# Kernel tuning notes

Hardware: AMD Instinct MI355X
Metric: run time of the kernel (lower is better)

The kernel has to match this reference:

```python
import math
import jax, jax.numpy as jnp
from jax import lax
import numpy as np

D_MODEL = 2048
BATCH = 2
SEQ = 4096
DEPTH = 1
DEC_BATCH = 128
DEC_SEQ = 4
PAST_LEN = 16384

N_META = 16
WINDOW = 128
BLOCK = 128
A_HEADS = 16
A_KV_HEADS = 4
A_GROUP = A_HEADS // A_KV_HEADS
A_HEAD_DIM = 64
A_ROT_DIM = A_HEAD_DIM // 4
A_ROPE_THETA = 500000.0
A_WIDTH = A_HEADS * A_HEAD_DIM
A_KV_WIDTH = A_KV_HEADS * A_HEAD_DIM
R_HEADS = 8
R_KEY_DIM = 128
R_VAL_DIM = 256
R_QK_WIDTH = R_HEADS * R_KEY_DIM
R_V_WIDTH = R_HEADS * R_VAL_DIM
R_ROPE_THETA = 10000.0
R_CHUNK = 128
EPS = 1e-6
GN_EPS = 1e-5
NEG_INF = -1e30
SPLITS = (A_WIDTH, A_KV_WIDTH, A_KV_WIDTH, A_WIDTH, R_QK_WIDTH, R_QK_WIDTH, R_V_WIDTH, R_V_WIDTH, D_MODEL, D_MODEL)
SPLIT_POINTS = tuple(int(s) for s in np.cumsum(SPLITS)[:-1])
IN_WIDTH = sum(SPLITS)


def rms_norm(x, g):
    xf = x.astype(jnp.float32)
    y = xf * lax.rsqrt(jnp.mean(xf * xf, axis=-1, keepdims=True) + EPS) * g.astype(jnp.float32)
    return y.astype(x.dtype)


def rope(x, pos, rot_dim, theta):
    half = rot_dim // 2
    inv = jnp.exp(-math.log(theta) * 2.0 * jnp.arange(half, dtype=jnp.float32) / rot_dim)
    ang = pos.astype(jnp.float32)[:, None] * inv[None, :]
    cos = jnp.cos(ang)[:, None, :]
    sin = jnp.sin(ang)[:, None, :]
    xf = x[..., :rot_dim].astype(jnp.float32)
    x1, x2 = xf[..., :half], xf[..., half:]
    rot = jnp.concatenate([x1 * cos - x2 * sin, x2 * cos + x1 * sin], axis=-1).astype(x.dtype)
    return jnp.concatenate([rot, x[..., rot_dim:]], axis=-1)


def layer_inputs(h, pos, norm_g, w_in, q_g, k_g):
    b, t = h.shape[0], h.shape[1]
    u = jnp.einsum('btd,de->bte', rms_norm(h, norm_g), w_in)
    qa, ka, va, za, qr, kr, vr, zr, ga, gr = jnp.split(u, SPLIT_POINTS, axis=-1)
    qa = rope(rms_norm(qa.reshape(b, t, A_HEADS, A_HEAD_DIM), q_g), pos, A_ROT_DIM, A_ROPE_THETA)
    qa = qa.reshape(b, t, A_KV_HEADS, A_GROUP, A_HEAD_DIM)
    ka = rope(rms_norm(ka.reshape(b, t, A_KV_HEADS, A_HEAD_DIM), k_g), pos, A_ROT_DIM, A_ROPE_THETA)
    va = va.reshape(b, t, A_KV_HEADS, A_HEAD_DIM)
    qr = rope(qr.reshape(b, t, R_HEADS, R_KEY_DIM), pos, R_KEY_DIM, R_ROPE_THETA).astype(jnp.float32)
    kr = (rope(kr.reshape(b, t, R_HEADS, R_KEY_DIM), pos, R_KEY_DIM, R_ROPE_THETA).astype(jnp.float32)
          * (R_KEY_DIM ** -0.5))
    vr = vr.reshape(b, t, R_HEADS, R_VAL_DIM).astype(jnp.float32)
    return (qa, ka, va), (qr, kr, vr), (za, zr, ga, gr)


def sink_attend(q, k, v, mask, sink):
    s = jnp.einsum('...qhgd,...khd->...hgqk', q, k).astype(jnp.float32) * (A_HEAD_DIM ** -0.5)
    s = jnp.where(mask, s, NEG_INF)
    sk = sink.astype(jnp.float32)[:, :, None, None]
    m = jnp.maximum(jnp.max(s, axis=-1, keepdims=True), sk)
    p = jnp.exp(s - m)
    p = p / (jnp.sum(p, axis=-1, keepdims=True) + jnp.exp(sk - m))
    o = jnp.einsum('...hgqk,...khd->...qhgd', p.astype(v.dtype), v)
    return o.reshape(o.shape[:-3] + (A_WIDTH,))


def retention_chunk(S, q, k, v, lg):
    S = S.astype(jnp.float32)
    c = q.shape[1]
    idx = jnp.arange(c, dtype=jnp.float32)
    rel = idx[:, None] - idx[None, :]
    decay = jnp.where(rel >= 0, jnp.exp(jnp.maximum(rel, 0.0)[None] * lg[:, None, None]), 0.0)
    inner = jnp.einsum('bihd,bjhd->bhij', q, k) * decay
    o = jnp.einsum('bhij,bjhe->bihe', inner, v)
    o = o + jnp.einsum('bihd,bhde->bihe', q, S) * jnp.exp((idx[:, None] + 1.0) * lg[None, :])[..., None]
    wk = jnp.exp((c - 1.0 - idx)[:, None] * lg[None, :])
    S_new = jnp.exp(c * lg)[:, None, None] * S + jnp.einsum('bjhd,bjhe->bhde', k * wk[..., None], v)
    return o, S_new


def retention_scan(S0, q, k, v, lg):
    b, t, h = q.shape[0], q.shape[1], q.shape[2]
    n = t // R_CHUNK

    def to_chunks(a):
        return a.reshape(b, n, R_CHUNK, h, a.shape[-1]).swapaxes(0, 1)

    def step(S, qkv):
        o, S = retention_chunk(S, qkv[0], qkv[1], qkv[2], lg)
        return S, o

    S, o = lax.scan(step, S0, (to_chunks(q), to_chunks(k), to_chunks(v)))
    return o.swapaxes(0, 1).reshape(b, t, h, R_VAL_DIM), S


def merge_out(o_a, o_r, gates, gn_g, gn_b, w_pa, w_pr, w_o):
    za, zr, ga, gr = gates
    mu = jnp.mean(o_r, axis=-1, keepdims=True)
    var = jnp.mean(jnp.square(o_r - mu), axis=-1, keepdims=True)
    o_r = ((o_r - mu) * lax.rsqrt(var + GN_EPS)).reshape(o_r.shape[:-2] + (R_V_WIDTH,))
    o_r = (o_r * gn_g.astype(jnp.float32) + gn_b.astype(jnp.float32)).astype(zr.dtype)
    y_a = (o_a * jax.nn.silu(za)) @ w_pa
    y_r = (o_r * jax.nn.silu(zr)) @ w_pr
    return (jax.nn.sigmoid(ga) * y_a + jax.nn.sigmoid(gr) * y_r) @ w_o


def setup_inputs(seed: int = 0) -> dict:
    key = jax.random.key(seed)
    ks = jax.random.split(key, 18)
    win_buf = min(WINDOW, PAST_LEN)
    f = jnp.float32
    nrm = jax.random.normal
    return {
        "x_prompt": nrm(ks[0], (BATCH, SEQ, D_MODEL), f),
        "x_sample": nrm(ks[1], (DEC_BATCH, DEC_SEQ, D_MODEL), f),
        "cache_win_k": nrm(ks[2], (DEPTH, DEC_BATCH, win_buf, A_KV_HEADS, A_HEAD_DIM), f),
        "cache_win_v": nrm(ks[3], (DEPTH, DEC_BATCH, win_buf, A_KV_HEADS, A_HEAD_DIM), f),
        "state_ret": 0.5 * nrm(ks[4], (DEPTH, DEC_BATCH, R_HEADS, R_KEY_DIM, R_VAL_DIM), f),
        "meta_tokens": nrm(ks[5], (N_META, D_MODEL), f),
        "norm_gain": 1.0 + 0.02 * nrm(ks[6], (DEPTH, D_MODEL), f),
        "w_in": nrm(ks[7], (DEPTH, D_MODEL, IN_WIDTH), f) * D_MODEL ** -0.5,
        "q_norm_gain": 1.0 + 0.02 * nrm(ks[8], (DEPTH, A_HEAD_DIM), f),
        "k_norm_gain": 1.0 + 0.02 * nrm(ks[9], (DEPTH, A_HEAD_DIM), f),
        "attn_sinks": 0.5 * nrm(ks[10], (DEPTH, A_HEADS), f),
        "ret_gn_gain": 1.0 + 0.02 * nrm(ks[11], (DEPTH, R_V_WIDTH), f),
        "ret_gn_bias": 0.02 * nrm(ks[12], (DEPTH, R_V_WIDTH), f),
        "w_branch_attn": nrm(ks[13], (DEPTH, A_WIDTH, D_MODEL), f) * A_WIDTH ** -0.5,
        "w_branch_ret": nrm(ks[14], (DEPTH, R_V_WIDTH, D_MODEL), f) * R_V_WIDTH ** -0.5,
        "w_out": nrm(ks[15], (DEPTH, D_MODEL, D_MODEL), f) * D_MODEL ** -0.5,
    }


def reference(x_prompt, x_sample, cache_win_k, cache_win_v, state_ret, meta_tokens, norm_gain, w_in,
              q_norm_gain, k_norm_gain, attn_sinks, ret_gn_gain, ret_gn_bias, w_branch_attn,
              w_branch_ret, w_out):
    lg = jnp.asarray(np.log(1.0 - np.exp(np.linspace(np.log(1.0 / 32), np.log(1.0 / 512), R_HEADS)))
                     .astype(np.float32))
    b_p, t_p = x_prompt.shape[0], x_prompt.shape[1]
    b_s, t_s = x_sample.shape[0], x_sample.shape[1]
    win_buf = cache_win_k.shape[2]
    nb = t_p // BLOCK

    pos_m = jnp.arange(N_META)
    pos_p = N_META + jnp.arange(t_p)
    pos_s = PAST_LEN + jnp.arange(t_s)

    mask_m = jnp.tril(jnp.ones((N_META, N_META), bool))
    qi = jnp.arange(BLOCK)[:, None]
    kj = jnp.arange(2 * BLOCK)[None, :] - BLOCK
    band = (kj <= qi) & (kj > qi - WINDOW)
    band = band[None] & ((jnp.arange(nb)[:, None, None] * BLOCK + kj[None]) >= 0)
    mask_p = jnp.concatenate([jnp.ones((nb, BLOCK, N_META), bool), band], axis=-1)[None, :, None, None]
    kpos = jnp.concatenate([PAST_LEN - win_buf + jnp.arange(win_buf), pos_s])
    band_s = ((kpos[None] <= pos_s[:, None]) & (kpos[None] > pos_s[:, None] - WINDOW)
              & (kpos[None] >= N_META))
    mask_s = jnp.concatenate([jnp.ones((t_s, N_META), bool), band_s], axis=-1)

    h_m = meta_tokens[None].astype(x_prompt.dtype)
    h_p = x_prompt
    h_s = x_sample
    wk_p, wv_p, rs_p, wk_s, wv_s, rs_s = [], [], [], [], [], []
    for l in range(DEPTH):
        sink = attn_sinks[l].reshape(A_KV_HEADS, A_GROUP)
        lw = (norm_gain[l], w_in[l], q_norm_gain[l], k_norm_gain[l])
        mw = (ret_gn_gain[l], ret_gn_bias[l], w_branch_attn[l], w_branch_ret[l], w_out[l])

        (qm, km, vm), (rqm, rkm, rvm), gm = layer_inputs(h_m, pos_m, *lw)
        o_am = sink_attend(qm, km, vm, mask_m, sink)
        o_rm, S_m = retention_chunk(jnp.zeros((1, R_HEADS, R_KEY_DIM, R_VAL_DIM), jnp.float32),
                                    rqm, rkm, rvm, lg)
        h_m_next = h_m + merge_out(o_am, o_rm, gm, *mw)

        (qp, kp, vp), (rqp, rkp, rvp), gp = layer_inputs(h_p, pos_p, *lw)
        qb = qp.reshape(b_p, nb, BLOCK, A_KV_HEADS, A_GROUP, A_HEAD_DIM)
        kb = kp.reshape(b_p, nb, BLOCK, A_KV_HEADS, A_HEAD_DIM)
        vb = vp.reshape(b_p, nb, BLOCK, A_KV_HEADS, A_HEAD_DIM)
        shp = (b_p, nb, N_META, A_KV_HEADS, A_HEAD_DIM)
        k_all = jnp.concatenate([jnp.broadcast_to(km[:, None], shp).astype(kb.dtype),
                                 jnp.concatenate([jnp.zeros_like(kb[:, :1]), kb[:, :-1]], axis=1), kb], axis=2)
        v_all = jnp.concatenate([jnp.broadcast_to(vm[:, None], shp).astype(vb.dtype),
                                 jnp.concatenate([jnp.zeros_like(vb[:, :1]), vb[:, :-1]], axis=1), vb], axis=2)
        o_ap = sink_attend(qb, k_all, v_all, mask_p, sink).reshape(b_p, t_p, A_WIDTH)
        S0 = jnp.broadcast_to(S_m, (b_p, R_HEADS, R_KEY_DIM, R_VAL_DIM))
        o_rp, S_p = retention_scan(S0, rqp, rkp, rvp, lg)
        h_p = h_p + merge_out(o_ap, o_rp, gp, *mw)
        wk_p.append(kp[:, -win_buf:])
        wv_p.append(vp[:, -win_buf:])
        rs_p.append(S_p)

        (qs, ks_, vs), (rqs, rks, rvs), gs = layer_inputs(h_s, pos_s, *lw)
        kw = jnp.concatenate([cache_win_k[l].astype(ks_.dtype), ks_], axis=1)
        vw = jnp.concatenate([cache_win_v[l].astype(vs.dtype), vs], axis=1)
        shs = (b_s, N_META, A_KV_HEADS, A_HEAD_DIM)
        k_all_s = jnp.concatenate([jnp.broadcast_to(km[0], shs).astype(kw.dtype), kw], axis=1)
        v_all_s = jnp.concatenate([jnp.broadcast_to(vm[0], shs).astype(vw.dtype), vw], axis=1)
        o_as = sink_attend(qs, k_all_s, v_all_s, mask_s, sink)
        o_rs, S_s = retention_chunk(state_ret[l], rqs, rks, rvs, lg)
        h_s = h_s + merge_out(o_as, o_rs, gs, *mw)
        wk_s.append(kw[:, -win_buf:])
        wv_s.append(vw[:, -win_buf:])
        rs_s.append(S_s)

        h_m = h_m_next

    win_k_prompt = jnp.stack(wk_p)
    win_v_prompt = jnp.stack(wv_p)
    ret_prompt = jnp.stack(rs_p)
    win_k_sample = jnp.stack(wk_s)
    win_v_sample = jnp.stack(wv_s)
    ret_sample = jnp.stack(rs_s)
    return (h_p, h_s, win_k_prompt, win_v_prompt, ret_prompt, win_k_sample, win_v_sample, ret_sample)
```

## Files before the change

### kernel.hip

```cpp
#include <hip/hip_runtime.h>
#include <hip/hip_cooperative_groups.h>
#include <cstdio>
namespace cg = cooperative_groups;

#define LAS __attribute__((address_space(3)))
typedef unsigned short bf16_t;
typedef short bf16x8 __attribute__((ext_vector_type(8)));
typedef short bf16x4 __attribute__((ext_vector_type(4)));
typedef float f32x4 __attribute__((ext_vector_type(4)));
typedef float f32x2 __attribute__((ext_vector_type(2)));
typedef unsigned u32x4 __attribute__((ext_vector_type(4)));
typedef unsigned u32x2 __attribute__((ext_vector_type(2)));

constexpr int DM = 2048, NIN = 12800, MROWS = 8960, MR2 = 8704, TOKP = 8192, ROW_S = 8192, ROW_M = 8704;
constexpr int C_QA = 0, C_KA = 1024, C_VA = 1280, C_ZA = 1536, C_QR = 2560, C_KR = 3584, C_VR = 4608, C_ZR = 6656, C_GA = 8704, C_GR = 10752;
constexpr int UTP = 8960;
constexpr int UT_VA = 0, UT_KR = 256, UT_VR = 1280;
constexpr int TABP = 4128;
constexpr int KCAT = 3072;
constexpr size_t OFF_XN = 0, OFF_WINT = 36700160, OFF_ACAT = 0, OFF_MRG = 53477376;
constexpr size_t OFF_WCAT = 89128960, OFF_WO = OFF_WCAT + 12582912, OFF_U = OFF_WO + 8388608, OFF_UT = OFF_U + 229376000;
constexpr size_t OFF_UCT = OFF_UT + 59637760, OFF_SMT = OFF_UCT + 67108864, OFF_SPT = OFF_SMT + 1048576, OFF_TAB = OFF_SPT + 33554432;
constexpr size_t OFF_COSA = OFF_TAB, OFF_SINA = OFF_COSA + 132096, OFF_COSR = OFF_SINA + 132096, OFF_SINR = OFF_COSR + 1056768;
constexpr size_t OFF_COSRT = OFF_SINR + 1056768, OFF_SINRT = OFF_COSRT + 1056768, WS_END = OFF_SINRT + 1056768;
// ... 231 lines not shown
        for (int q = 0; q < 8; ++q) {
            if (q + 1 < 8) {
#pragma unroll
                for (int k = 0; k < 4; ++k) xv[(q + 1) & 1][k] = *(const f32x4*)(Xb + GOFF(q + 1, k)); }
#pragma unroll
            for (int k = 0; k < 4; ++k) *(f32x4*)(Yb + GOFF(q, k)) = xv[q & 1][k] + acc[q >> 2][k >> 1][q & 3][k & 1];
            __builtin_amdgcn_sched_barrier(0);
        }
#undef GOFF
    }
};

__device__ __forceinline__ void wtile(const float* W, int N, bf16_t* Wt, int ldt, int koff, int k0, int n0, LAS float* sT, int tid) {
    const int r = tid >> 3, cg = (tid & 7) * 4;
    const float* src = W + (size_t)(k0 + r) * N + n0 + cg;
    f32x4 v[4];
#pragma unroll
    for (int q = 0; q < 4; ++q) v[q] = __builtin_nontemporal_load((const f32x4*)(src + q * 32));
#pragma unroll
    for (int q = 0; q < 4; ++q) { LAS float* d = sT + r * 129 + cg + q * 32; d[0] = v[q][0]; d[1] = v[q][1]; d[2] = v[q][2]; d[3] = v[q][3]; }
    __syncthreads();
    const int n = tid >> 2, k8 = (tid & 3) * 8;
#pragma unroll
    for (int hlf = 0; hlf < 2; ++hlf) { float o[8];
#pragma unroll
        for (int i = 0; i < 8; ++i) o[i] = sT[(k8 + hlf * 32 + i) * 129 + n];
        *(u32x4*)(Wt + (size_t)(n0 + n) * ldt + koff + k0 + k8 + hlf * 32) = pack8(o); }
    __syncthreads();
}
__device__ void phase0(const Params& p, LAS unsigned char* lds) {
    const int tid = threadIdx.x, lane = tid & 63, wid = tid >> 6, bid = blockIdx.x, nb = gridDim.x;
    unsigned char* ws = p.ws;
    { float* cosA = (float*)(ws + OFF_COSA); float* sinA = (float*)(ws + OFF_SINA);
      for (int e = bid * 512 + tid; e < 4116 * 8; e += nb * 512) { const int pidx = e >> 3, i = e & 7; const double pos = pidx < 4112 ? (double)pidx : (double)(16384 + pidx - 4112);
          const double inv = exp(-13.122363377404328 * (2.0 * i / 16.0)); double rev = pos * inv * 0.15915494309189535; rev -= rint(rev);
          cosA[e] = __builtin_amdgcn_cosf((float)rev); sinA[e] = __builtin_amdgcn_sinf((float)rev); }
      float* cosR = (float*)(ws + OFF_COSR); float* sinR = (float*)(ws + OFF_SINR); float* cosRT = (float*)(ws + OFF_COSRT); float* sinRT = (float*)(ws + OFF_SINRT);
      for (int e = bid * 512 + tid; e < 4116 * 64; e += nb * 512) { const int pidx = e >> 6, i = e & 63; const double pos = pidx < 4112 ? (double)pidx : (double)(16384 + pidx - 4112);
          const double inv = exp(-9.210340371976182 * (2.0 * i / 128.0)); double rev = pos * inv * 0.15915494309189535; rev -= rint(rev);
          const float c = __builtin_amdgcn_cosf((float)rev), s = __builtin_amdgcn_sinf((float)rev);
          cosR[e] = c; sinR[e] = s; cosRT[i * TABP + pidx] = c; sinRT[i * TABP + pidx] = s; } }
    { bf16_t* Xn = (bf16_t*)(ws + OFF_XN);
// ... 5 lines not shown
              for (int i = 0; i < 4; ++i) *(u32x4*)(dst + (i * 64 + lane) * 8) = (u32x4){0u, 0u, 0u, 0u};
              continue; }
          f32x4 v[8]; float ss = 0.f;
#pragma unroll
          for (int i = 0; i < 8; ++i) { v[i] = *(const f32x4*)(src + (i * 64 + lane) * 4); ss += v[i][0] * v[i][0] + v[i][1] * v[i][1] + v[i][2] * v[i][2] + v[i][3] * v[i][3]; }
#pragma unroll
          for (int o = 1; o < 64; o <<= 1) ss += __shfl_xor(ss, o);
          const float rs = rsqrtf(ss * (1.0f / 2048.0f) + 1e-6f);
#pragma unroll
          for (int i = 0; i < 8; ++i) { const f32x4 g = *(const f32x4*)(p.norm_g + (i * 64 + lane) * 4);
              u32x2 w; w.x = cvt_pk_bf16(v[i][0] * rs * g[0], v[i][1] * rs * g[1]); w.y = cvt_pk_bf16(v[i][2] * rs * g[2], v[i][3] * rs * g[3]);
              *(u32x2*)(dst + (i * 64 + lane) * 4) = w; }
      } }
    { LAS float* sT = (LAS float*)lds;
      bf16_t* WinT = (bf16_t*)(ws + OFF_WINT); bf16_t* WcatT = (bf16_t*)(ws + OFF_WCAT); bf16_t* WoT = (bf16_t*)(ws + OFF_WO);
      for (int t = bid; t < 4480; t += nb) {
          if (t < 3200) { const int kt = t / 100, ntile = t % 100; wtile(p.w_in, NIN, WinT, DM, 0, kt * 64, ntile * 128, sT, tid); }
          else if (t < 3456) { const int q = t - 3200, kt = q >> 4, ntile = q & 15; wtile(p.w_pa, DM, WcatT, KCAT, 0, kt * 64, ntile * 128, sT, tid); }
          else if (t < 3968) { const int q = t - 3456, kt = q >> 4, ntile = q & 15; wtile(p.w_pr, DM, WcatT, KCAT, 1024, kt * 64, ntile * 128, sT, tid); }
          else { const int q = t - 3968, kt = q >> 4, ntile = q & 15; wtile(p.w_o, DM, WoT, DM, 0, kt * 64, ntile * 128, sT, tid); }
      } }
}

__device__ __forceinline__ void headnorm_rope(float (&x)[64], const LAS float* gain, const float* __restrict__ cs, const float* __restrict__ sn, float scale) {
    float ss = 0.f;
#pragma unroll
    for (int d = 0; d < 64; ++d) ss += x[d] * x[d];
    const float rs = rsqrtf(ss * (1.0f / 64.0f) + 1e-6f);
#pragma unroll
    for (int d4 = 0; d4 < 16; ++d4) { const f32x4 g = *(const LAS f32x4*)(gain + d4 * 4); x[d4 * 4] *= rs * g[0]; x[d4 * 4 + 1] *= rs * g[1]; x[d4 * 4 + 2] *= rs * g[2]; x[d4 * 4 + 3] *= rs * g[3]; }
#pragma unroll
    for (int i = 0; i < 8; ++i) { const float c = cs[i], s = sn[i], x1 = x[i], x2 = x[i + 8]; x[i] = x1 * c - x2 * s; x[i + 8] = x2 * c + x1 * s; }
#pragma unroll
    for (int d = 0; d < 64; ++d) x[d] *= scale;
}
// ... 43 lines not shown
#pragma unroll
    for (int k2 = 0; k2 < NKT / 2; ++k2) {
        u32x4 pw; pw.x = cvt_pk_bf16(s[2 * k2][0], s[2 * k2][1]); pw.y = cvt_pk_bf16(s[2 * k2][2], s[2 * k2][3]); pw.z = cvt_pk_bf16(s[2 * k2 + 1][0], s[2 * k2 + 1][1]); pw.w = cvt_pk_bf16(s[2 * k2 + 1][2], s[2 * k2 + 1][3]);
        const bf16x8 pf = __builtin_bit_cast(bf16x8, pw);
#pragma unroll
        for (int dt = 0; dt < 4; ++dt) { const LAS bf16_t* vr = sVt + (dt * 16 + fr) * vp + k2 * 32 + fq * 4;
            const u32x2 lo = *(const LAS u32x2*)vr, hi = *(const LAS u32x2*)(vr + 16);
            const u32x4 vw = (u32x4){lo.x, lo.y, hi.x, hi.y};
            o[dt] = __builtin_amdgcn_mfma_f32_16x16x32_bf16(__builtin_bit_cast(bf16x8, vw), pf, o[dt], 0, 0, 0); }
    }
#pragma unroll
    for (int dt = 0; dt < 4; ++dt) o[dt] *= inv;
}

__device__ void attn_prompt_item(const Params& p, LAS unsigned char* lds, int item) {
    int tid_ = threadIdx.x; asm volatile("" : "+v"(tid_)); const int tid = tid_, lane = tid & 63, wid = tid >> 6;
    const int kvh = item & 3, blk = (item >> 2) & 31, b = item >> 7;
    const bf16_t* U = (const bf16_t*)(p.ws + OFF_U); const bf16_t* UT = (const bf16_t*)(p.ws + OFF_UT); bf16_t* Acat = (bf16_t*)(p.ws + OFF_ACAT);
    const float* cosA = (const float*)(p.ws + OFF_COSA); const float* sinA = (const float*)(p.ws + OFF_SINA);
    constexpr int QP = 72, KP = 72, VP = 296;
    LAS bf16_t* sQ = (LAS bf16_t*)lds; LAS bf16_t* sK = sQ + 512 * QP; LAS bf16_t* sVt = sK + 288 * KP; LAS float* sG = (LAS float*)(sVt + 64 * VP);
    const int tok0 = blk * 128;
    if (tid < 128) sG[tid] = tid < 64 ? p.q_g[tid] : p.k_g[tid - 64];
    __syncthreads();
    {
        const int g = tid >> 7, tok = tid & 127; const int row = b * 4096 + tok0 + tok; const int pidx = 16 + tok0 + tok;
        float x[64]; load_row64_bf16(U + (size_t)row * NIN + C_QA + (kvh * 4 + g) * 64, x);
        headnorm_rope(x, sG, cosA + pidx * 8, sinA + pidx * 8, 0.125f);
        store_row64_lds(sQ + tid * QP, x);
    }
    __builtin_amdgcn_sched_barrier(0);
    if (tid < 288) {
        float x[64];
        int row = -1, pidx = 0;
        if (tid < 16) { row = ROW_M + tid; pidx = tid; }
        else if (tid < 272) { const int tk = tok0 - 128 + (tid - 16); if (tk >= 0) { row = b * 4096 + tk; pidx = 16 + tk; } }
        if (row >= 0) { load_row64_bf16(U + (size_t)row * NIN + C_KA + kvh * 64, x); headnorm_rope(x, sG + 64, cosA + pidx * 8, sinA + pidx * 8, 1.0f); }
        else {
#pragma unroll
            for (int d = 0; d < 64; ++d) x[d] = 0.f; }
        store_row64_lds(sK + tid * KP, x);
        if (blk == 31 && tid >= 144 && tid < 272) store_row64_f32(p.out + O_WKP + ((size_t)(b * 128 + (tid - 144)) * 4 + kvh) * 64, x);
    }
    for (int c = tid; c < 64 * 37; c += 512) { const int d = c / 37, ch = c % 37; u32x4 w = (u32x4){0u, 0u, 0u, 0u};
        const bf16_t* src = UT + (size_t)(UT_VA + kvh * 64 + d) * UTP;
        if (ch < 2) w = *(const u32x4*)(src + ROW_M + ch * 8);
        else if (ch < 34) { const int tk = tok0 - 128 + (ch - 2) * 8; if (tk >= 0) w = *(const u32x4*)(src + b * 4096 + tk); }
        *(LAS u32x4*)(sVt + d * VP + ch * 8) = w; }
    if (blk == 31) for (int e = tid; e < 128 * 64; e += 512) { const int tk = e >> 6, d = e & 63;
        p.out[O_WVP + ((size_t)(b * 128 + tk) * 4 + kvh) * 64 + d] = bf2f(U[(size_t)(b * 4096 + 3968 + tk) * NIN + C_VA + kvh * 64 + d]); }
    __syncthreads();
    const int g = wid >> 1, half = wid & 1, fr = lane & 15, fq = lane >> 4;
    const float sinkv = p.sinks[kvh * 4 + g];
#pragma unroll 1
    for (int mt_ = 0; mt_ < 4; ++mt_) {
        int mt = mt_; asm volatile("" : "+s"(mt));
        const int qi = half * 64 + mt * 16 + fr;
        f32x4 o[4];
        auto mask = [&](int kidx) -> bool { const int kj = kidx - 144; return kidx < 16 || (kidx < 272 && kj <= qi && kj > qi - 128 && tok0 + kj >= 0); };
        const size_t row = (size_t)(b * 4096 + tok0 + qi); const int hc = (kvh * 4 + g) * 64;
        u32x2 zq[4];
#pragma unroll
        for (int dt = 0; dt < 4; ++dt) zq[dt] = *(const u32x2*)(U + row * NIN + C_ZA + hc + dt * 16 + fq * 4);
        attn_tile16<18>(sQ + (g * 128 + half * 64 + mt * 16) * QP, QP, sK, KP, sVt, VP, sinkv, mask, o, lane);
#pragma unroll
        for (int dt = 0; dt < 4; ++dt) { const int d = dt * 16 + fq * 4;
            const u32x2 zw = zq[dt];
            u32x2 w; w.x = cvt_pk_bf16(o[dt][0] * siluf_(bf_lo(zw.x)), o[dt][1] * siluf_(bf_hi(zw.x))); w.y = cvt_pk_bf16(o[dt][2] * siluf_(bf_lo(zw.y)), o[dt][3] * siluf_(bf_hi(zw.y)));
            *(u32x2*)(Acat + row * KCAT + hc + d) = w; }
    }
    __syncthreads();
}

__device__ void attn_sample_item(const Params& p, LAS unsigned char* lds, int item) {
    int tid_ = threadIdx.x; asm volatile("" : "+v"(tid_)); const int tid = tid_, lane = tid & 63, wid = tid >> 6;
    const int kvh = item & 3, bs = item >> 2;
    const bf16_t* U = (const bf16_t*)(p.ws + OFF_U); const bf16_t* UT = (const bf16_t*)(p.ws + OFF_UT); bf16_t* Acat = (bf16_t*)(p.ws + OFF_ACAT);
    const float* cosA = (const float*)(p.ws + OFF_COSA); const float* sinA = (const float*)(p.ws + OFF_SINA);
    constexpr int QP = 72, KP = 72, VP = 168;
    LAS bf16_t* sQ = (LAS bf16_t*)lds; LAS bf16_t* sK = sQ + 16 * QP; LAS bf16_t* sVt = sK + 160 * KP; LAS float* sG = (LAS float*)(sVt + 64 * VP);
    if (tid < 128) sG[tid] = tid < 64 ? p.q_g[tid] : p.k_g[tid - 64];
    __syncthreads();
    if (tid < 160) {
        float x[64];
        if (tid < 16) { load_row64_bf16(U + (size_t)(ROW_M + tid) * NIN + C_KA + kvh * 64, x); headnorm_rope(x, sG + 64, cosA + tid * 8, sinA + tid * 8, 1.0f); }
        else if (tid < 144) { const int c = tid - 16; load_row64_f32(p.cache_k + ((size_t)(bs * 128 + c) * 4 + kvh) * 64, x);
            if (c >= 4) store_row64_f32(p.out + O_WKS + ((size_t)(bs * 128 + c - 4) * 4 + kvh) * 64, x); }
        else if (tid < 148) { const int i = tid - 144; load_row64_bf16(U + (size_t)(ROW_S + bs * 4 + i) * NIN + C_KA + kvh * 64, x);
            headnorm_rope(x, sG + 64, cosA + (4112 + i) * 8, sinA + (4112 + i) * 8, 1.0f);
            store_row64_f32(p.out + O_WKS + ((size_t)(bs * 128 + 124 + i) * 4 + kvh) * 64, x); }
        else {
#pragma unroll
            for (int d = 0; d < 64; ++d) x[d] = 0.f; }
        store_row64_lds(sK + tid * KP, x);
    } else if (tid >= 192 && tid < 208) {
        const int r = tid - 192, g = r >> 2, i = r & 3;
        float x[64]; load_row64_bf16(U + (size_t)(ROW_S + bs * 4 + i) * NIN + C_QA + (kvh * 4 + g) * 64, x);
        headnorm_rope(x, sG, cosA + (4112 + i) * 8, sinA + (4112 + i) * 8, 0.125f);
        store_row64_lds(sQ + r * QP, x);
    }
    for (int e = tid; e < 168 * 64; e += 512) { const int d = e & 63, key = e >> 6; float v = 0.f;
        if (key < 16) v = bf2f(UT[(size_t)(UT_VA + kvh * 64 + d) * UTP + ROW_M + key]);
        else if (key < 144) { const int c = key - 16; v = p.cache_v[((size_t)(bs * 128 + c) * 4 + kvh) * 64 + d]; if (c >= 4) p.out[O_WVS + ((size_t)(bs * 128 + c - 4) * 4 + kvh) * 64 + d] = v; }
        else if (key < 148) { const int i = key - 144; v = bf2f(U[(size_t)(ROW_S + bs * 4 + i) * NIN + C_VA + kvh * 64 + d]); p.out[O_WVS + ((size_t)(bs * 128 + 124 + i) * 4 + kvh) * 64 + d] = v; }
        sVt[d * VP + key] = f2bf(v); }
    __syncthreads();
    if (wid == 0) {
        const int fr = lane & 15, fq = lane >> 4, g = fr >> 2, i = fr & 3;
        const float sinkv = p.sinks[kvh * 4 + g];
        f32x4 o[4];
        auto mask = [&](int kidx) -> bool { return kidx < 16 || (kidx < 144 ? (kidx - 16) > i : (kidx < 148 && (kidx - 144) <= i)); };
        attn_tile16<10>(sQ, QP, sK, KP, sVt, VP, sinkv, mask, o, lane);
        const size_t row = (size_t)(ROW_S + bs * 4 + i); const int hc = (kvh * 4 + g) * 64;
        u32x2 zq[4];
#pragma unroll
        for (int dt = 0; dt < 4; ++dt) zq[dt] = *(const u32x2*)(U + row * NIN + C_ZA + hc + dt * 16 + fq * 4);
#pragma unroll
        for (int dt = 0; dt < 4; ++dt) { const int d = dt * 16 + fq * 4;
            const u32x2 zw = zq[dt];
            u32x2 w; w.x = cvt_pk_bf16(o[dt][0] * siluf_(bf_lo(zw.x)), o[dt][1] * siluf_(bf_hi(zw.x))); w.y = cvt_pk_bf16(o[dt][2] * siluf_(bf_lo(zw.y)), o[dt][3] * siluf_(bf_hi(zw.y)));
            *(u32x2*)(Acat + row * KCAT + hc + d) = w; }
    }
    __syncthreads();
}

__device__ void ret_chunk_item(const Params& p, LAS unsigned char* lds, int item) {
    int tid_ = threadIdx.x; asm volatile("" : "+v"(tid_)); const int tid = tid_, lane = tid & 63, wid = tid >> 6, fr = lane & 15, fq = lane >> 4;
    const bf16_t* UT = (const bf16_t*)(p.ws + OFF_UT);
    const float* cosRT = (const float*)(p.ws + OFF_COSRT); const float* sinRT = (const float*)(p.ws + OFF_SINRT);
    int h, tokrow0, pidx0, C, nks; float* dst;
    if (item < 512) { h = item & 7; const int c = (item >> 3) & 31, b = item >> 8; tokrow0 = b * 4096 + c * 128; pidx0 = 16 + c * 128; C = 128; nks = 4; dst = (float*)(p.ws + OFF_UCT) + (size_t)item * 32768; }
    else { h = item - 512; tokrow0 = ROW_M; pidx0 = 0; C = 16; nks = 1; dst = (float*)(p.ws + OFF_SMT) + (size_t)h * 32768; }
    const int ntok = nks * 32;
    constexpr int TP = 136;
    LAS bf16_t* sKt = (LAS bf16_t*)lds; LAS bf16_t* sVt = sKt + 128 * TP;
    const float lg2 = lg2_of(h);
    const int nch = ntok >> 3;
    for (int t = tid; t < 64 * nch; t += 512) { const int i = t / nch, ch = t % nch;
        const bf16_t* s1 = UT + (size_t)(UT_KR + h * 128 + i) * UTP + tokrow0 + ch * 8;
        const u32x4 wa = *(const u32x4*)s1, wb = *(const u32x4*)(s1 + (size_t)64 * UTP);
        float a[8], bb[8], cs[8], sn[8], o1[8], o2[8]; unpack8(wa, a); unpack8(wb, bb);
        const float* cp = cosRT + i * TABP + pidx0 + ch * 8; const float* sp = sinRT + i * TABP + pidx0 + ch * 8;
        const f32x4 c0 = *(const f32x4*)cp, c1 = *(const f32x4*)(cp + 4), s0 = *(const f32x4*)sp, s1v = *(const f32x4*)(sp + 4);
        cs[0] = c0[0]; cs[1] = c0[1]; cs[2] = c0[2]; cs[3] = c0[3]; cs[4] = c1[0]; cs[5] = c1[1]; cs[6] = c1[2]; cs[7] = c1[3];
        sn[0] = s0[0]; sn[1] = s0[1]; sn[2] = s0[2]; sn[3] = s0[3]; sn[4] = s1v[0]; sn[5] = s1v[1]; sn[6] = s1v[2]; sn[7] = s1v[3];
#pragma unroll
        for (int e = 0; e < 8; ++e) { const int j = ch * 8 + e; const float w = j < C ? 0.08838834764831845f * __builtin_amdgcn_exp2f((float)(C - 1 - j) * lg2) : 0.f;
            o1[e] = (a[e] * cs[e] - bb[e] * sn[e]) * w; o2[e] = (bb[e] * cs[e] + a[e] * sn[e]) * w; }
        *(LAS u32x4*)(sKt + i * TP + ch * 8) = pack8(o1); *(LAS u32x4*)(sKt + (i + 64) * TP + ch * 8) = pack8(o2); }
    for (int t = tid; t < 256 * nch; t += 512) { const int dv = t / nch, ch = t % nch;
        *(LAS u32x4*)(sVt + dv * TP + ch * 8) = *(const u32x4*)(UT + (size_t)(UT_VR + h * 256 + dv) * UTP + tokrow0 + ch * 8); }
    __syncthreads();
    {
        bf16x8 af[4];
#pragma unroll
        for (int ks = 0; ks < 4; ++ks) af[ks] = ks < nks ? *(const LAS bf16x8*)(sKt + (wid * 16 + fr) * TP + ks * 32 + fq * 8) : (bf16x8){0, 0, 0, 0, 0, 0, 0, 0};
#pragma unroll 4
        for (int nt = 0; nt < 16; ++nt) { f32x4 acc = (f32x4){0.f, 0.f, 0.f, 0.f};
#pragma unroll
            for (int ks = 0; ks < 4; ++ks) if (ks < nks) { const bf16x8 bf = *(const LAS bf16x8*)(sVt + (nt * 16 + fr) * TP + ks * 32 + fq * 8); acc = __builtin_amdgcn_mfma_f32_16x16x32_bf16(af[ks], bf, acc, 0, 0, 0); }
            *(f32x4*)(dst + (size_t)(nt * 16 + fr) * 128 + wid * 16 + fq * 4) = acc; }
    }
    __syncthreads();
}

__device__ void ret_sample_item(const Params& p, LAS unsigned char* lds, int item) {
    int tid_ = threadIdx.x; asm volatile("" : "+v"(tid_)); const int tid = tid_, lane = tid & 63, wid = tid >> 6;
    const int h = item & 7, bs = item >> 3;
    const bf16_t* U = (const bf16_t*)(p.ws + OFF_U); bf16_t* Acat = (bf16_t*)(p.ws + OFF_ACAT);
    const float* cosR = (const float*)(p.ws + OFF_COSR); const float* sinR = (const float*)(p.ws + OFF_SINR);
    LAS float* sq = (LAS float*)lds;
    LAS float* sk = sq + 512;
    LAS float* sv = sk + 512;
    LAS float* sdot = sv + 1024;
    LAS float* sred = sdot + 16;
    LAS float* red = sred + 48;
    const float lg2 = lg2_of(h);
    const int dv4 = lane * 4;
    const size_t sbase = ((size_t)(bs * 8 + h) * 128 + wid * 16) * 256 + dv4;
    const float* Sp = p.state + sbase; float* So = p.out + O_RS + sbase;
    f32x4 S[16];
#pragma unroll
// ... 82 lines not shown
    for (int k = 0; k < 8; ++k) ua[k] = *(const f32x4*)(UcT + off0 + (size_t)(16 + k) * 262144);
#pragma unroll
    for (int k = 0; k < 8; ++k) { u32x2 w; w.x = cvt_pk_bf16(S[0], S[1]); w.y = cvt_pk_bf16(S[2], S[3]); *(u32x2*)(SpT + off0 + (size_t)(8 + k) * 262144) = w; S = g128 * S + ub[k]; }
#pragma unroll
    for (int k = 0; k < 8; ++k) ub[k] = *(const f32x4*)(UcT + off0 + (size_t)(24 + k) * 262144);
#pragma unroll
    for (int k = 0; k < 8; ++k) { u32x2 w; w.x = cvt_pk_bf16(S[0], S[1]); w.y = cvt_pk_bf16(S[2], S[3]); *(u32x2*)(SpT + off0 + (size_t)(16 + k) * 262144) = w; S = g128 * S + ua[k]; }
#pragma unroll
    for (int k = 0; k < 8; ++k) { u32x2 w; w.x = cvt_pk_bf16(S[0], S[1]); w.y = cvt_pk_bf16(S[2], S[3]); *(u32x2*)(SpT + off0 + (size_t)(24 + k) * 262144) = w; S = g128 * S + ub[k]; }
    const int dv = rem >> 5, dk = (rem & 31) * 4;
    float* o = p.out + O_RP + ((size_t)(b * 8 + h) * 128 + dk) * 256 + dv;
    o[0] = S[0]; o[256] = S[1]; o[512] = S[2]; o[768] = S[3];
}

__device__ void ret_out_item(const Params& p, LAS unsigned char* lds, int item) {
    int tid_ = threadIdx.x; asm volatile("" : "+v"(tid_)); const int tid = tid_, lane = tid & 63, wid = tid >> 6, fr = lane & 15, fq = lane >> 4;
    const int h = item & 7, c = (item >> 3) & 31, b = item >> 8;
    const bf16_t* U = (const bf16_t*)(p.ws + OFF_U); const bf16_t* UT = (const bf16_t*)(p.ws + OFF_UT); bf16_t* Acat = (bf16_t*)(p.ws + OFF_ACAT);
    const bf16_t* SpT = (const bf16_t*)(p.ws + OFF_SPT) + (size_t)item * 32768;
    const float* cosR = (const float*)(p.ws + OFF_COSR); const float* sinR = (const float*)(p.ws + OFF_SINR);
    constexpr int TP = 136;
    LAS bf16_t* sK = (LAS bf16_t*)lds; LAS bf16_t* sX = sK + 128 * TP; LAS float* sGN = (LAS float*)(sX + 256 * TP);
    const int tokrow0 = b * 4096 + c * 128, pidx0 = 16 + c * 128;
    sGN[tid] = tid < 256 ? p.gn_g[h * 256 + tid] : p.gn_b[h * 256 + tid - 256];
    const float lg2 = lg2_of(h);
    bf16x8 qf[4];
    { const int i = wid * 16 + fr; const bf16_t* src = U + (size_t)(tokrow0 + i) * NIN + C_QR + h * 128 + fq * 8;
      float x[4][8];
#pragma unroll
      for (int ks = 0; ks < 4; ++ks) { const u32x4 w = *(const u32x4*)(src + ks * 32); unpack8(w, x[ks]); }
#pragma unroll
      for (int ks = 0; ks < 2; ++ks) { const float* cp = cosR + (size_t)(pidx0 + i) * 64 + ks * 32 + fq * 8; const float* sp = sinR + (size_t)(pidx0 + i) * 64 + ks * 32 + fq * 8;
          const f32x4 c0 = *(const f32x4*)cp, c1 = *(const f32x4*)(cp + 4), s0 = *(const f32x4*)sp, s1 = *(const f32x4*)(sp + 4);
#pragma unroll
          for (int e = 0; e < 8; ++e) { const float cs = e < 4 ? c0[e & 3] : c1[e & 3], sn = e < 4 ? s0[e & 3] : s1[e & 3]; const float x1 = x[ks][e], x2 = x[ks + 2][e];
              x[ks][e] = x1 * cs - x2 * sn; x[ks + 2][e] = x2 * cs + x1 * sn; } }
#pragma unroll
      for (int ks = 0; ks < 4; ++ks) qf[ks] = __builtin_bit_cast(bf16x8, pack8(x[ks])); }
    for (int t = tid; t < 1024; t += 512) { const int j = t >> 3, ch = t & 7;
        const bf16_t* src = U + (size_t)(tokrow0 + j) * NIN + C_KR + h * 128 + ch * 8;
        const u32x4 wa = *(const u32x4*)src, wb = *(const u32x4*)(src + 64);
        float a[8], bb[8], o1[8], o2[8]; unpack8(wa, a); unpack8(wb, bb);
        const float* cp = cosR + (size_t)(pidx0 + j) * 64 + ch * 8; const float* sp = sinR + (size_t)(pidx0 + j) * 64 + ch * 8;
        const f32x4 c0 = *(const f32x4*)cp, c1 = *(const f32x4*)(cp + 4), s0 = *(const f32x4*)sp, s1 = *(const f32x4*)(sp + 4);
#pragma unroll
        for (int e = 0; e < 8; ++e) { const float cs = e < 4 ? c0[e & 3] : c1[e & 3], sn = e < 4 ? s0[e & 3] : s1[e & 3];
            o1[e] = (a[e] * cs - bb[e] * sn) * 0.08838834764831845f; o2[e] = (bb[e] * cs + a[e] * sn) * 0.08838834764831845f; }
        *(LAS u32x4*)(sK + j * TP + ch * 8) = pack8(o1); *(LAS u32x4*)(sK + j * TP + 64 + ch * 8) = pack8(o2); }
    for (int t = tid; t < 4096; t += 512) { const int dv = t >> 4, ch = t & 15;
        *(LAS u32x4*)(sX + dv * TP + ch * 8) = *(const u32x4*)(UT + (size_t)(UT_VR + h * 256 + dv) * UTP + tokrow0 + ch * 8); }
    __syncthreads();
    const int iq = wid * 16 + fr;
    bf16x8 pf[4];
#pragma unroll
    for (int k2 = 0; k2 < 4; ++k2) {
        u32x4 pw = (u32x4){0u, 0u, 0u, 0u};
        if (2 * k2 <= wid) {
            f32x4 s0 = (f32x4){0.f, 0.f, 0.f, 0.f}, s1 = (f32x4){0.f, 0.f, 0.f, 0.f};
#pragma unroll
            for (int ks = 0; ks < 4; ++ks) { const bf16x8 k0 = *(const LAS bf16x8*)(sK + (k2 * 32 + fr) * TP + ks * 32 + fq * 8), k1 = *(const LAS bf16x8*)(sK + (k2 * 32 + 16 + fr) * TP + ks * 32 + fq * 8);
                s0 = __builtin_amdgcn_mfma_f32_16x16x32_bf16(k0, qf[ks], s0, 0, 0, 0); s1 = __builtin_amdgcn_mfma_f32_16x16x32_bf16(k1, qf[ks], s1, 0, 0, 0); }
            float v[8];
#pragma unroll
            for (int r = 0; r < 4; ++r) { const int j0 = k2 * 32 + fq * 4 + r, j1 = j0 + 16;
                v[r] = j0 <= iq ? s0[r] * __builtin_amdgcn_exp2f(-(float)(j0 + 1) * lg2) : 0.f; v[4 + r] = j1 <= iq ? s1[r] * __builtin_amdgcn_exp2f(-(float)(j1 + 1) * lg2) : 0.f; }
            pw = pack8(v);
        }
        pf[k2] = __builtin_bit_cast(bf16x8, pw);
    }
    f32x4 o[16];
#pragma unroll
    for (int dt = 0; dt < 16; ++dt) { o[dt] = (f32x4){0.f, 0.f, 0.f, 0.f};
#pragma unroll
        for (int k2 = 0; k2 < 4; ++k2) if (2 * k2 <= wid) { const LAS bf16_t* vr = sX + (dt * 16 + fr) * TP + k2 * 32 + fq * 4;
            const u32x2 lo = *(const LAS u32x2*)vr, hi = *(const LAS u32x2*)(vr + 16); const u32x4 vw = (u32x4){lo.x, lo.y, hi.x, hi.y};
            o[dt] = __builtin_amdgcn_mfma_f32_16x16x32_bf16(__builtin_bit_cast(bf16x8, vw), pf[k2], o[dt], 0, 0, 0); } }
    __syncthreads();
    for (int t = tid; t < 4096; t += 512) { const int dv = t >> 4, ch = t & 15; *(LAS u32x4*)(sX + dv * TP + ch * 8) = *(const u32x4*)(SpT + (size_t)dv * 128 + ch * 8); }
    __syncthreads();
    const size_t row = (size_t)(tokrow0 + iq);
    u32x2 zr[16];
#pragma unroll
    for (int dt = 0; dt < 16; ++dt) zr[dt] = *(const u32x2*)(U + row * NIN + C_ZR + h * 256 + dt * 16 + fq * 4);
#pragma unroll
    for (int dt = 0; dt < 16; ++dt)
#pragma unroll
        for (int ks = 0; ks < 4; ++ks) { const bf16x8 sf = *(const LAS bf16x8*)(sX + (dt * 16 + fr) * TP + ks * 32 + fq * 8); o[dt] = __builtin_amdgcn_mfma_f32_16x16x32_bf16(sf, qf[ks], o[dt], 0, 0, 0); }
    const float gi1 = __builtin_amdgcn_exp2f((float)(iq + 1) * lg2);
    float sum = 0.f;
#pragma unroll
    for (int dt = 0; dt < 16; ++dt) { o[dt] *= gi1; sum += (o[dt][0] + o[dt][1]) + (o[dt][2] + o[dt][3]); }
    sum += __shfl_xor(sum, 16); sum += __shfl_xor(sum, 32);
    const float mean = sum * (1.0f / 256.0f);
// ... 80 lines not shown
```

Baseline: 1.153 ms.

## Batch global loads into registers before LDS stores and widen weight transpose tiles

Several staging loops that loaded global data and immediately stored it to LDS now issue all loads into a register array first, then do the LDS stores, so more memory requests are in flight. The weight transpose tiles double from 128 to 256 columns, and the sample V staging becomes vectorized along head dims instead of scalar gathers. The Sp load in ret_out is hoisted ahead of the barrier, and the wave index is made uniform with readfirstlane. The changes raise register pressure and use a larger LDS transpose buffer.

Result: faster. 1.100 ms (-4.6%).

```diff
diff --git a/kernel.hip b/kernel.hip
--- a/kernel.hip
+++ b/kernel.hip
@@ -269,18 +269,19 @@
 __device__ __forceinline__ void wtile(const float* W, int N, bf16_t* Wt, int ldt, int koff, int k0, int n0, LAS float* sT, int tid) {
     const int r = tid >> 3, cg = (tid & 7) * 4;
     const float* src = W + (size_t)(k0 + r) * N + n0 + cg;
-    f32x4 v[4];
-#pragma unroll
-    for (int q = 0; q < 4; ++q) v[q] = __builtin_nontemporal_load((const f32x4*)(src + q * 32));
-#pragma unroll
-    for (int q = 0; q < 4; ++q) { LAS float* d = sT + r * 129 + cg + q * 32; d[0] = v[q][0]; d[1] = v[q][1]; d[2] = v[q][2]; d[3] = v[q][3]; }
-    __syncthreads();
-    const int n = tid >> 2, k8 = (tid & 3) * 8;
-#pragma unroll
-    for (int hlf = 0; hlf < 2; ++hlf) { float o[8];
-#pragma unroll
-        for (int i = 0; i < 8; ++i) o[i] = sT[(k8 + hlf * 32 + i) * 129 + n];
-        *(u32x4*)(Wt + (size_t)(n0 + n) * ldt + koff + k0 + k8 + hlf * 32) = pack8(o); }
+    f32x4 v[8];
+#pragma unroll
+    for (int q = 0; q < 8; ++q) v[q] = __builtin_nontemporal_load((const f32x4*)(src + q * 32));
+#pragma unroll
+    for (int q = 0; q < 8; ++q) { LAS float* d = sT + r * 257 + cg + q * 32; d[0] = v[q][0]; d[1] = v[q][1]; d[2] = v[q][2]; d[3] = v[q][3]; }
+    __syncthreads();
+    const int nn = tid >> 2, k8 = (tid & 3) * 8;
+#pragma unroll
+    for (int q = 0; q < 4; ++q) { const int n = nn + q * 128; float o[8];
+#pragma unroll
+        for (int i = 0; i < 8; ++i) o[i] = sT[(k8 + (q & 1) * 32 + i) * 257 + nn + (q >> 1) * 128];
+        (void)n;
+        *(u32x4*)(Wt + (size_t)(n0 + nn + (q >> 1) * 128) * ldt + koff + k0 + k8 + (q & 1) * 32) = pack8(o); }
     __syncthreads();
 }
 __device__ void phase0(const Params& p, LAS unsigned char* lds) {
@@ -316,11 +317,11 @@
       } }
     { LAS float* sT = (LAS float*)lds;
       bf16_t* WinT = (bf16_t*)(ws + OFF_WINT); bf16_t* WcatT = (bf16_t*)(ws + OFF_WCAT); bf16_t* WoT = (bf16_t*)(ws + OFF_WO);
-      for (int t = bid; t < 4480; t += nb) {
-          if (t < 3200) { const int kt = t / 100, ntile = t % 100; wtile(p.w_in, NIN, WinT, DM, 0, kt * 64, ntile * 128, sT, tid); }
-          else if (t < 3456) { const int q = t - 3200, kt = q >> 4, ntile = q & 15; wtile(p.w_pa, DM, WcatT, KCAT, 0, kt * 64, ntile * 128, sT, tid); }
-          else if (t < 3968) { const int q = t - 3456, kt = q >> 4, ntile = q & 15; wtile(p.w_pr, DM, WcatT, KCAT, 1024, kt * 64, ntile * 128, sT, tid); }
-          else { const int q = t - 3968, kt = q >> 4, ntile = q & 15; wtile(p.w_o, DM, WoT, DM, 0, kt * 64, ntile * 128, sT, tid); }
+      for (int t = bid; t < 2240; t += nb) {
+          if (t < 1600) { const int kt = t / 50, ntile = t % 50; wtile(p.w_in, NIN, WinT, DM, 0, kt * 64, ntile * 256, sT, tid); }
+          else if (t < 1728) { const int q = t - 1600, kt = q >> 3, ntile = q & 7; wtile(p.w_pa, DM, WcatT, KCAT, 0, kt * 64, ntile * 256, sT, tid); }
+          else if (t < 1984) { const int q = t - 1728, kt = q >> 3, ntile = q & 7; wtile(p.w_pr, DM, WcatT, KCAT, 1024, kt * 64, ntile * 256, sT, tid); }
+          else { const int q = t - 1984, kt = q >> 3, ntile = q & 7; wtile(p.w_o, DM, WoT, DM, 0, kt * 64, ntile * 256, sT, tid); }
       } }
 }
 
@@ -394,7 +395,7 @@
 }
 
 __device__ void attn_prompt_item(const Params& p, LAS unsigned char* lds, int item) {
-    int tid_ = threadIdx.x; asm volatile("" : "+v"(tid_)); const int tid = tid_, lane = tid & 63, wid = tid >> 6;
+    int tid_ = threadIdx.x; asm volatile("" : "+v"(tid_)); const int tid = tid_, lane = tid & 63, wid = __builtin_amdgcn_readfirstlane(tid >> 6);
     const int kvh = item & 3, blk = (item >> 2) & 31, b = item >> 7;
     const bf16_t* U = (const bf16_t*)(p.ws + OFF_U); const bf16_t* UT = (const bf16_t*)(p.ws + OFF_UT); bf16_t* Acat = (bf16_t*)(p.ws + OFF_ACAT);
     const float* cosA = (const float*)(p.ws + OFF_COSA); const float* sinA = (const float*)(p.ws + OFF_SINA);
@@ -422,13 +423,20 @@
         store_row64_lds(sK + tid * KP, x);
         if (blk == 31 && tid >= 144 && tid < 272) store_row64_f32(p.out + O_WKP + ((size_t)(b * 128 + (tid - 144)) * 4 + kvh) * 64, x);
     }
-    for (int c = tid; c < 64 * 37; c += 512) { const int d = c / 37, ch = c % 37; u32x4 w = (u32x4){0u, 0u, 0u, 0u};
-        const bf16_t* src = UT + (size_t)(UT_VA + kvh * 64 + d) * UTP;
-        if (ch < 2) w = *(const u32x4*)(src + ROW_M + ch * 8);
-        else if (ch < 34) { const int tk = tok0 - 128 + (ch - 2) * 8; if (tk >= 0) w = *(const u32x4*)(src + b * 4096 + tk); }
-        *(LAS u32x4*)(sVt + d * VP + ch * 8) = w; }
-    if (blk == 31) for (int e = tid; e < 128 * 64; e += 512) { const int tk = e >> 6, d = e & 63;
-        p.out[O_WVP + ((size_t)(b * 128 + tk) * 4 + kvh) * 64 + d] = bf2f(U[(size_t)(b * 4096 + 3968 + tk) * NIN + C_VA + kvh * 64 + d]); }
+    { u32x4 tmp[5];
+#pragma unroll
+      for (int q = 0; q < 5; ++q) { const int c = tid + q * 512; tmp[q] = (u32x4){0u, 0u, 0u, 0u};
+        if (c < 64 * 37) { const int d = c / 37, ch = c % 37; const bf16_t* src = UT + (size_t)(UT_VA + kvh * 64 + d) * UTP;
+          if (ch < 2) tmp[q] = *(const u32x4*)(src + ROW_M + ch * 8);
+          else if (ch < 34) { const int tk = tok0 - 128 + (ch - 2) * 8; if (tk >= 0) tmp[q] = *(const u32x4*)(src + b * 4096 + tk); } } }
+#pragma unroll
+      for (int q = 0; q < 5; ++q) { const int c = tid + q * 512; if (c < 64 * 37) { const int d = c / 37, ch = c % 37; *(LAS u32x4*)(sVt + d * VP + ch * 8) = tmp[q]; } } }
+    if (blk == 31) { u32x4 tmp[2];
+#pragma unroll
+      for (int q = 0; q < 2; ++q) { const int e = tid + q * 512; const int tk = e >> 3, d8 = (e & 7) * 8; tmp[q] = *(const u32x4*)(U + (size_t)(b * 4096 + 3968 + tk) * NIN + C_VA + kvh * 64 + d8); }
+#pragma unroll
+      for (int q = 0; q < 2; ++q) { const int e = tid + q * 512; const int tk = e >> 3, d8 = (e & 7) * 8; float x[8]; unpack8(tmp[q], x);
+        float* o = p.out + O_WVP + ((size_t)(b * 128 + tk) * 4 + kvh) * 64 + d8; *(f32x4*)o = (f32x4){x[0], x[1], x[2], x[3]}; *(f32x4*)(o + 4) = (f32x4){x[4], x[5], x[6], x[7]}; } }
     __syncthreads();
     const int g = wid >> 1, half = wid & 1, fr = lane & 15, fq = lane >> 4;
     const float sinkv = p.sinks[kvh * 4 + g];
@@ -453,7 +461,7 @@
 }
 
 __device__ void attn_sample_item(const Params& p, LAS unsigned char* lds, int item) {
-    int tid_ = threadIdx.x; asm volatile("" : "+v"(tid_)); const int tid = tid_, lane = tid & 63, wid = tid >> 6;
+    int tid_ = threadIdx.x; asm volatile("" : "+v"(tid_)); const int tid = tid_, lane = tid & 63, wid = __builtin_amdgcn_readfirstlane(tid >> 6);
     const int kvh = item & 3, bs = item >> 2;
     const bf16_t* U = (const bf16_t*)(p.ws + OFF_U); const bf16_t* UT = (const bf16_t*)(p.ws + OFF_UT); bf16_t* Acat = (bf16_t*)(p.ws + OFF_ACAT);
     const float* cosA = (const float*)(p.ws + OFF_COSA); const float* sinA = (const float*)(p.ws + OFF_SINA);
@@ -479,11 +487,23 @@
         headnorm_rope(x, sG, cosA + (4112 + i) * 8, sinA + (4112 + i) * 8, 0.125f);
         store_row64_lds(sQ + r * QP, x);
     }
-    for (int e = tid; e < 168 * 64; e += 512) { const int d = e & 63, key = e >> 6; float v = 0.f;
-        if (key < 16) v = bf2f(UT[(size_t)(UT_VA + kvh * 64 + d) * UTP + ROW_M + key]);
-        else if (key < 144) { const int c = key - 16; v = p.cache_v[((size_t)(bs * 128 + c) * 4 + kvh) * 64 + d]; if (c >= 4) p.out[O_WVS + ((size_t)(bs * 128 + c - 4) * 4 + kvh) * 64 + d] = v; }
-        else if (key < 148) { const int i = key - 144; v = bf2f(U[(size_t)(ROW_S + bs * 4 + i) * NIN + C_VA + kvh * 64 + d]); p.out[O_WVS + ((size_t)(bs * 128 + 124 + i) * 4 + kvh) * 64 + d] = v; }
-        sVt[d * VP + key] = f2bf(v); }
+    { float xv[3][8];
+#pragma unroll
+      for (int q = 0; q < 3; ++q) { const int t = tid + q * 512; const int key = t >> 3, d8 = (t & 7) * 8;
+#pragma unroll
+        for (int e = 0; e < 8; ++e) xv[q][e] = 0.f;
+        if (t < 168 * 8) {
+          if (key < 16) { const u32x4 w = *(const u32x4*)(U + (size_t)(ROW_M + key) * NIN + C_VA + kvh * 64 + d8); unpack8(w, xv[q]); }
+          else if (key < 144) { const float* s = p.cache_v + ((size_t)(bs * 128 + key - 16) * 4 + kvh) * 64 + d8; const f32x4 a = *(const f32x4*)s, c = *(const f32x4*)(s + 4);
+              xv[q][0] = a[0]; xv[q][1] = a[1]; xv[q][2] = a[2]; xv[q][3] = a[3]; xv[q][4] = c[0]; xv[q][5] = c[1]; xv[q][6] = c[2]; xv[q][7] = c[3]; }
+          else if (key < 148) { const u32x4 w = *(const u32x4*)(U + (size_t)(ROW_S + bs * 4 + key - 144) * NIN + C_VA + kvh * 64 + d8); unpack8(w, xv[q]); } } }
+#pragma unroll
+      for (int q = 0; q < 3; ++q) { const int t = tid + q * 512; const int key = t >> 3, d8 = (t & 7) * 8;
+        if (t < 168 * 8) {
+#pragma unroll
+          for (int e = 0; e < 8; ++e) sVt[(d8 + e) * VP + key] = f2bf(xv[q][e]);
+          if (key >= 20 && key < 148) { float* o = p.out + O_WVS + ((size_t)(bs * 128 + key - 20) * 4 + kvh) * 64 + d8;
+              *(f32x4*)o = (f32x4){xv[q][0], xv[q][1], xv[q][2], xv[q][3]}; *(f32x4*)(o + 4) = (f32x4){xv[q][4], xv[q][5], xv[q][6], xv[q][7]}; } } } }
     __syncthreads();
     if (wid == 0) {
         const int fr = lane & 15, fq = lane >> 4, g = fr >> 2, i = fr & 3;
@@ -505,7 +525,7 @@
 }
 
 __device__ void ret_chunk_item(const Params& p, LAS unsigned char* lds, int item) {
-    int tid_ = threadIdx.x; asm volatile("" : "+v"(tid_)); const int tid = tid_, lane = tid & 63, wid = tid >> 6, fr = lane & 15, fq = lane >> 4;
+    int tid_ = threadIdx.x; asm volatile("" : "+v"(tid_)); const int tid = tid_, lane = tid & 63, wid = __builtin_amdgcn_readfirstlane(tid >> 6), fr = lane & 15, fq = lane >> 4;
     const bf16_t* UT = (const bf16_t*)(p.ws + OFF_UT);
     const float* cosRT = (const float*)(p.ws + OFF_COSRT); const float* sinRT = (const float*)(p.ws + OFF_SINRT);
     int h, tokrow0, pidx0, C, nks; float* dst;
@@ -515,8 +535,9 @@
     constexpr int TP = 136;
     LAS bf16_t* sKt = (LAS bf16_t*)lds; LAS bf16_t* sVt = sKt + 128 * TP;
     const float lg2 = lg2_of(h);
-    const int nch = ntok >> 3;
-    for (int t = tid; t < 64 * nch; t += 512) { const int i = t / nch, ch = t % nch;
+    const int nshift = nks == 4 ? 4 : 2, nch = 1 << nshift;
+#pragma unroll
+    for (int q = 0; q < 2; ++q) { const int t = tid + q * 512; if (t < (64 << nshift)) { const int i = t >> nshift, ch = t & (nch - 1);
         const bf16_t* s1 = UT + (size_t)(UT_KR + h * 128 + i) * UTP + tokrow0 + ch * 8;
         const u32x4 wa = *(const u32x4*)s1, wb = *(const u32x4*)(s1 + (size_t)64 * UTP);
         float a[8], bb[8], cs[8], sn[8], o1[8], o2[8]; unpack8(wa, a); unpack8(wb, bb);
@@ -527,9 +548,12 @@
 #pragma unroll
         for (int e = 0; e < 8; ++e) { const int j = ch * 8 + e; const float w = j < C ? 0.08838834764831845f * __builtin_amdgcn_exp2f((float)(C - 1 - j) * lg2) : 0.f;
             o1[e] = (a[e] * cs[e] - bb[e] * sn[e]) * w; o2[e] = (bb[e] * cs[e] + a[e] * sn[e]) * w; }
-        *(LAS u32x4*)(sKt + i * TP + ch * 8) = pack8(o1); *(LAS u32x4*)(sKt + (i + 64) * TP + ch * 8) = pack8(o2); }
-    for (int t = tid; t < 256 * nch; t += 512) { const int dv = t / nch, ch = t % nch;
-        *(LAS u32x4*)(sVt + dv * TP + ch * 8) = *(const u32x4*)(UT + (size_t)(UT_VR + h * 256 + dv) * UTP + tokrow0 + ch * 8); }
+        *(LAS u32x4*)(sKt + i * TP + ch * 8) = pack8(o1); *(LAS u32x4*)(sKt + (i + 64) * TP + ch * 8) = pack8(o2); } }
+    { u32x4 tmp[8];
+#pragma unroll
+      for (int q = 0; q < 8; ++q) { const int t = tid + q * 512; if (t < (256 << nshift)) { const int dv = t >> nshift, ch = t & (nch - 1); tmp[q] = *(const u32x4*)(UT + (size_t)(UT_VR + h * 256 + dv) * UTP + tokrow0 + ch * 8); } }
+#pragma unroll
+      for (int q = 0; q < 8; ++q) { const int t = tid + q * 512; if (t < (256 << nshift)) { const int dv = t >> nshift, ch = t & (nch - 1); *(LAS u32x4*)(sVt + dv * TP + ch * 8) = tmp[q]; } } }
     __syncthreads();
     {
         bf16x8 af[4];
@@ -545,7 +569,7 @@
 }
 
 __device__ void ret_sample_item(const Params& p, LAS unsigned char* lds, int item) {
-    int tid_ = threadIdx.x; asm volatile("" : "+v"(tid_)); const int tid = tid_, lane = tid & 63, wid = tid >> 6;
+    int tid_ = threadIdx.x; asm volatile("" : "+v"(tid_)); const int tid = tid_, lane = tid & 63, wid = __builtin_amdgcn_readfirstlane(tid >> 6);
     const int h = item & 7, bs = item >> 3;
     const bf16_t* U = (const bf16_t*)(p.ws + OFF_U); bf16_t* Acat = (bf16_t*)(p.ws + OFF_ACAT);
     const float* cosR = (const float*)(p.ws + OFF_COSR); const float* sinR = (const float*)(p.ws + OFF_SINR);
@@ -658,7 +682,7 @@
 }
 
 __device__ void ret_out_item(const Params& p, LAS unsigned char* lds, int item) {
-    int tid_ = threadIdx.x; asm volatile("" : "+v"(tid_)); const int tid = tid_, lane = tid & 63, wid = tid >> 6, fr = lane & 15, fq = lane >> 4;
+    int tid_ = threadIdx.x; asm volatile("" : "+v"(tid_)); const int tid = tid_, lane = tid & 63, wid = __builtin_amdgcn_readfirstlane(tid >> 6), fr = lane & 15, fq = lane >> 4;
     const int h = item & 7, c = (item >> 3) & 31, b = item >> 8;
     const bf16_t* U = (const bf16_t*)(p.ws + OFF_U); const bf16_t* UT = (const bf16_t*)(p.ws + OFF_UT); bf16_t* Acat = (bf16_t*)(p.ws + OFF_ACAT);
     const bf16_t* SpT = (const bf16_t*)(p.ws + OFF_SPT) + (size_t)item * 32768;
@@ -681,7 +705,8 @@
               x[ks][e] = x1 * cs - x2 * sn; x[ks + 2][e] = x2 * cs + x1 * sn; } }
 #pragma unroll
       for (int ks = 0; ks < 4; ++ks) qf[ks] = __builtin_bit_cast(bf16x8, pack8(x[ks])); }
-    for (int t = tid; t < 1024; t += 512) { const int j = t >> 3, ch = t & 7;
+#pragma unroll
+    for (int q = 0; q < 2; ++q) { const int t = tid + q * 512; const int j = t >> 3, ch = t & 7;
         const bf16_t* src = U + (size_t)(tokrow0 + j) * NIN + C_KR + h * 128 + ch * 8;
         const u32x4 wa = *(const u32x4*)src, wb = *(const u32x4*)(src + 64);
         float a[8], bb[8], o1[8], o2[8]; unpack8(wa, a); unpack8(wb, bb);
@@ -691,8 +716,11 @@
         for (int e = 0; e < 8; ++e) { const float cs = e < 4 ? c0[e & 3] : c1[e & 3], sn = e < 4 ? s0[e & 3] : s1[e & 3];
             o1[e] = (a[e] * cs - bb[e] * sn) * 0.08838834764831845f; o2[e] = (bb[e] * cs + a[e] * sn) * 0.08838834764831845f; }
         *(LAS u32x4*)(sK + j * TP + ch * 8) = pack8(o1); *(LAS u32x4*)(sK + j * TP + 64 + ch * 8) = pack8(o2); }
-    for (int t = tid; t < 4096; t += 512) { const int dv = t >> 4, ch = t & 15;
-        *(LAS u32x4*)(sX + dv * TP + ch * 8) = *(const u32x4*)(UT + (size_t)(UT_VR + h * 256 + dv) * UTP + tokrow0 + ch * 8); }
+    { u32x4 tmp[8];
+#pragma unroll
+      for (int q = 0; q < 8; ++q) { const int t = tid + q * 512; const int dv = t >> 4, ch = t & 15; tmp[q] = *(const u32x4*)(UT + (size_t)(UT_VR + h * 256 + dv) * UTP + tokrow0 + ch * 8); }
+#pragma unroll
+      for (int q = 0; q < 8; ++q) { const int t = tid + q * 512; const int dv = t >> 4, ch = t & 15; *(LAS u32x4*)(sX + dv * TP + ch * 8) = tmp[q]; } }
     __syncthreads();
     const int iq = wid * 16 + fr;
     bf16x8 pf[4];
@@ -719,8 +747,12 @@
         for (int k2 = 0; k2 < 4; ++k2) if (2 * k2 <= wid) { const LAS bf16_t* vr = sX + (dt * 16 + fr) * TP + k2 * 32 + fq * 4;
             const u32x2 lo = *(const LAS u32x2*)vr, hi = *(const LAS u32x2*)(vr + 16); const u32x4 vw = (u32x4){lo.x, lo.y, hi.x, hi.y};
             o[dt] = __builtin_amdgcn_mfma_f32_16x16x32_bf16(__builtin_bit_cast(bf16x8, vw), pf[k2], o[dt], 0, 0, 0); } }
-    __syncthreads();
-    for (int t = tid; t < 4096; t += 512) { const int dv = t >> 4, ch = t & 15; *(LAS u32x4*)(sX + dv * TP + ch * 8) = *(const u32x4*)(SpT + (size_t)dv * 128 + ch * 8); }
+    { u32x4 tmp[8];
+#pragma unroll
+      for (int q = 0; q < 8; ++q) tmp[q] = *(const u32x4*)(SpT + (size_t)(tid + q * 512) * 8);
+      __syncthreads();
+#pragma unroll
+      for (int q = 0; q < 8; ++q) { const int t = tid + q * 512; const int dv = t >> 4, ch = t & 15; *(LAS u32x4*)(sX + dv * TP + ch * 8) = tmp[q]; } }
     __syncthreads();
     const size_t row = (size_t)(tokrow0 + iq);
     u32x2 zr[16];
```
